# Kernel optimization log

Hardware: AMD Instinct MI355X
Metric: run time of the kernel (lower is better)

Reference implementation:

```python
"""Interleaved hybrid decoder trunk: stick-breaking attention / chunked causal spatial-gating MLP,
each followed by a causal depthwise-conv gated FFN, DeepNorm post-LayerNorm residuals.

Inputs:  x (BATCH, SEQ, D_MODEL) float32 plus per-layer parameters (stacked by sub-layer type).
Output:  (BATCH, SEQ, D_MODEL).
Layer i uses token mixer (i mod 2): 0 = stick-breaking attention, 1 = chunked gMLP spatial gating.
"""
import jax, jax.numpy as jnp
from jax import lax

D_MODEL = 1024
BATCH = 32
SEQ = 2048
DEPTH = 4

N_MIXERS = 2
SB_HEADS = 16
SB_HEAD_DIM = D_MODEL // SB_HEADS
Q_BLOCK = 128
GMLP_WIDTH = 2 * D_MODEL
GMLP_GROUPS = 8
GMLP_CHUNK = 128
D_FF = ((8 * D_MODEL // 3 + 127) // 128) * 128
CONV_WIDTH = 3
LN_EPS = 1e-5
DEEPNORM_ALPHA = (2 * DEPTH) ** 0.25
DEEPNORM_BETA = (8 * DEPTH) ** -0.25
N_ATTN_LAYERS = (DEPTH + 1) // 2
N_GMLP_LAYERS = DEPTH // 2


def layer_norm(h, g, b):
    hf = h.astype(jnp.float32)
    mu = jnp.mean(hf, axis=-1, keepdims=True)
    var = jnp.mean(jnp.square(hf - mu), axis=-1, keepdims=True)
    y = (hf - mu) * lax.rsqrt(var + LN_EPS)
    return (y * g.astype(jnp.float32) + b.astype(jnp.float32)).astype(h.dtype)


def stick_breaking_attention(h, w_in, w_out):
    """h: (B,S,D). A[t,s] = beta_ts * prod_{s<j<t}(1-beta_tj), strictly causal, no positions."""
    B, S, _ = h.shape
    qkv = (h @ w_in).reshape(B, S, 3, SB_HEADS, SB_HEAD_DIM)
    q = jnp.transpose(qkv[:, :, 0], (0, 2, 1, 3))
    k = jnp.transpose(qkv[:, :, 1], (0, 2, 1, 3))
    v = jnp.transpose(qkv[:, :, 2], (0, 2, 1, 3))
    scale = SB_HEAD_DIM ** -0.5
    outs = []
    for blk in range(S // Q_BLOCK):
        q0 = blk * Q_BLOCK
        k_end = q0 + Q_BLOCK
        qb = q[:, :, q0:k_end]
        kb = k[:, :, :k_end]
        vb = v[:, :, :k_end]
        z = jnp.einsum('bhqd,bhkd->bhqk', qb, kb).astype(jnp.float32) * scale
        t_idx = q0 + jnp.arange(Q_BLOCK)[:, None]
        s_idx = jnp.arange(k_end)[None, :]
        causal = s_idx < t_idx
        log_beta = jax.nn.log_sigmoid(z)
        log_one_minus = jnp.where(causal, jax.nn.log_sigmoid(-z), 0.0)
        suffix = lax.cumsum(log_one_minus, axis=3, reverse=True) - log_one_minus
        a = jnp.where(causal, jnp.exp(log_beta + suffix), 0.0)
        outs.append(jnp.einsum('bhqk,bhkd->bhqd', a.astype(vb.dtype), vb))
    o = jnp.concatenate(outs, axis=2)
    o = jnp.transpose(o, (0, 2, 1, 3)).reshape(B, S, D_MODEL)
    return o @ w_out


def chunked_spatial_gating(h, w_in, ln_g, ln_b, w_s, b_s, w_out):
    """gMLP spatial gating within 128-position chunks, causal lower-triangular W_s per channel group."""
    B, S, _ = h.shape
    zz = jax.nn.gelu(h @ w_in)
    u, v = zz[..., :GMLP_WIDTH], zz[..., GMLP_WIDTH:]
    v = layer_norm(v, ln_g, ln_b)
    v = v.reshape(B, S // GMLP_CHUNK, GMLP_CHUNK, GMLP_GROUPS, GMLP_WIDTH // GMLP_GROUPS)
    tri = jnp.tril(jnp.ones((GMLP_CHUNK, GMLP_CHUNK), dtype=bool))
    w_causal = jnp.where(tri[None], w_s, 0.0).astype(v.dtype)
    s = jnp.einsum('gts,bnsgc->bntgc', w_causal, v)
    s = s + jnp.transpose(b_s, (1, 0))[None, None, :, :, None].astype(s.dtype)
    s = s.reshape(B, S, GMLP_WIDTH)
    return (u * s) @ w_out


def causal_depthwise_conv(a, w, b):
    """a: (B,S,C); w: (CONV_WIDTH,C); y[t] = sum_k w[k] * a[t-(CONV_WIDTH-1)+k] + b."""
    S = a.shape[1]
    pad = CONV_WIDTH - 1
    ap = jnp.pad(a, ((0, 0), (pad, 0), (0, 0)))
    y = b
    for tap in range(CONV_WIDTH):
        y = y + w[tap] * ap[:, tap:tap + S]
    return y


def conv_gated_ffn(h, w_up, conv_w, conv_b, w_down):
    a = h @ w_up
    a = causal_depthwise_conv(a, conv_w, conv_b)
    gate, val = a[..., :D_FF], a[..., D_FF:]
    return (jax.nn.silu(gate) * val) @ w_down


def setup_inputs(seed: int = 0) -> dict:
    key = jax.random.key(seed)
    ks = jax.random.split(key, 20)
    f32 = jnp.float32
    D, E, G, C, F = D_MODEL, GMLP_WIDTH, GMLP_GROUPS, GMLP_CHUNK, D_FF
    nrm = lambda k, shape, std: jax.random.normal(k, shape, f32) * std
    x = nrm(ks[0], (BATCH, SEQ, D), 1.0)
    attn_qk = nrm(ks[1], (N_ATTN_LAYERS, D, 2 * D), D ** -0.5)
    attn_v = nrm(ks[2], (N_ATTN_LAYERS, D, D), D ** -0.5 * DEEPNORM_BETA)
    attn_w_in = jnp.concatenate([attn_qk, attn_v], axis=-1)
    attn_w_out = nrm(ks[3], (N_ATTN_LAYERS, D, D), D ** -0.5 * DEEPNORM_BETA)
    gmlp_w_in = nrm(ks[4], (N_GMLP_LAYERS, D, 2 * E), D ** -0.5)
    gmlp_ln_g = 1.0 + nrm(ks[5], (N_GMLP_LAYERS, E), 0.02)
    gmlp_ln_b = nrm(ks[6], (N_GMLP_LAYERS, E), 0.02)
    gmlp_w_s = nrm(ks[7], (N_GMLP_LAYERS, G, C, C), C ** -0.5)
    gmlp_b_s = 1.0 + nrm(ks[8], (N_GMLP_LAYERS, G, C), 0.02)
    gmlp_w_out = nrm(ks[9], (N_GMLP_LAYERS, E, D), E ** -0.5 * DEEPNORM_BETA)
    ffn_w_up = nrm(ks[10], (DEPTH, D, 2 * F), D ** -0.5)
    ffn_conv_w = nrm(ks[11], (DEPTH, CONV_WIDTH, 2 * F), CONV_WIDTH ** -0.5)
    ffn_conv_b = nrm(ks[12], (DEPTH, 2 * F), 0.01)
    ffn_w_down = nrm(ks[13], (DEPTH, F, D), F ** -0.5 * DEEPNORM_BETA)
    ln_mix_g = 1.0 + nrm(ks[14], (DEPTH, D), 0.02)
    ln_mix_b = nrm(ks[15], (DEPTH, D), 0.02)
    ln_ffn_g = 1.0 + nrm(ks[16], (DEPTH, D), 0.02)
    ln_ffn_b = nrm(ks[17], (DEPTH, D), 0.02)
    return {"x": x, "attn_w_in": attn_w_in, "attn_w_out": attn_w_out,
            "gmlp_w_in": gmlp_w_in, "gmlp_ln_g": gmlp_ln_g, "gmlp_ln_b": gmlp_ln_b,
            "gmlp_w_s": gmlp_w_s, "gmlp_b_s": gmlp_b_s, "gmlp_w_out": gmlp_w_out,
            "ffn_w_up": ffn_w_up, "ffn_conv_w": ffn_conv_w, "ffn_conv_b": ffn_conv_b,
            "ffn_w_down": ffn_w_down, "ln_mix_g": ln_mix_g, "ln_mix_b": ln_mix_b,
            "ln_ffn_g": ln_ffn_g, "ln_ffn_b": ln_ffn_b}


def reference(x, attn_w_in, attn_w_out, gmlp_w_in, gmlp_ln_g, gmlp_ln_b, gmlp_w_s, gmlp_b_s,
              gmlp_w_out, ffn_w_up, ffn_conv_w, ffn_conv_b, ffn_w_down,
              ln_mix_g, ln_mix_b, ln_ffn_g, ln_ffn_b):
    h = x
    for i in range(DEPTH):
        j = i // N_MIXERS
        if i % N_MIXERS == 0:
            m = stick_breaking_attention(h, attn_w_in[j], attn_w_out[j])
        else:
            m = chunked_spatial_gating(h, gmlp_w_in[j], gmlp_ln_g[j], gmlp_ln_b[j],
                                       gmlp_w_s[j], gmlp_b_s[j], gmlp_w_out[j])
        h = layer_norm(DEEPNORM_ALPHA * h + m, ln_mix_g[i], ln_mix_b[i])
        f = conv_gated_ffn(h, ffn_w_up[i], ffn_conv_w[i], ffn_conv_b[i], ffn_w_down[i])
        h = layer_norm(DEEPNORM_ALPHA * h + f, ln_ffn_g[i], ln_ffn_b[i])
    return h
```

## Files before the change

kernel.hip:

```cpp
#include <hip/hip_runtime.h>
#include <hip/hip_cooperative_groups.h>
#include <cstdio>
#include <cstdint>
namespace cg = cooperative_groups;
__device__ __forceinline__ int opaque_tid() { int t = threadIdx.x; asm volatile("" : "+v"(t)); return t; }
namespace pg8 {
#define PG8_LAS __attribute__((address_space(3)))
typedef unsigned short bf16_t;
typedef short bf16x8 __attribute__((ext_vector_type(8)));
typedef float f32x4 __attribute__((ext_vector_type(4)));
typedef unsigned u32x4 __attribute__((ext_vector_type(4)));
constexpr int BM = 256, BK = 64, HALF = 128, HTB = HALF * BK * 2  , STAGE_BYTES = 8 * HTB, NXCD = 8, WGM = 8;

__host__ __device__ __forceinline__ int lds_byte(int r, int c) { const int st = (r >> 4) * 2 + (c >> 5), rr = r & 15, cc = c & 31, ob = rr * 64 + cc * 2; return st * 1024 + (ob ^ (((ob >> 9) & 1) << 5)); }
__host__ __device__ __forceinline__ void stage_rc(int b, int& R, int& C) { const int st = b / 1024, sb = b % 1024, swz = sb ^ (((sb >> 9) & 1) << 5); R = (st >> 1) * 16 + swz / 64; C = (st & 1) * 32 + (swz % 64) / 2; }
__host__ __device__ __forceinline__ int perm32(int rho) { const int n = rho >> 4, i = rho & 15; return 8 * (i >> 2) + 4 * n + (i & 3); }

struct Unit { int pm, pn; };
struct Gemm { const bf16_t* A; const bf16_t* Bt; int M, N, K; };

struct StaticOrder {
    int nM, nN, nwg, G, c, rev = 0;
    __host__ __device__ void init(int M, int N, int G_, int c_) { nM = M / BM; nN = N / BM; nwg = nM * nN; G = G_; c = c_; }
    __host__ __device__ bool next(int i, Unit& u) const {
        if ((long)i * G + c >= nwg) return false;
        const long L = (long)(rev ? (nwg / G - 1 - i) : i) * G + c;
        int wgid = (int)L; { const int q = nwg / NXCD, r = nwg % NXCD, xcd = wgid % NXCD, off = wgid / NXCD; wgid = (xcd < r ? xcd * (q + 1) : r * (q + 1) + (xcd - r) * q) + off; }
        const int nig = WGM * nN, gid = wgid / nig, fm = gid * WGM, gsz = (nM - fm) < WGM ? (nM - fm) : WGM;
        u.pm = fm + ((wgid % nig) % gsz); u.pn = (wgid % nig) / gsz; return true;
    }
    __device__ __forceinline__ void a_ready(const Unit&) const {}
    __device__ __forceinline__ void done(const Unit&) const {}
};
__device__ __forceinline__ unsigned cvt_pk_bf16(float lo, float hi) { unsigned r; asm volatile("v_cvt_pk_bf16_f32 %0, %1, %2" : "=v"(r) : "v"(lo), "v"(hi)); return r; }
typedef float f32x2 __attribute__((ext_vector_type(2)));
typedef unsigned u32x2e __attribute__((ext_vector_type(2)));
__device__ __forceinline__ float gelu_tanh(float x) {
    const float t = x * (-2.302208198f + (-0.1029432397f) * x * x);
    return x * __builtin_amdgcn_rcpf(1.0f + __builtin_amdgcn_exp2f(t));
}
struct EpiBf16 {
    static constexpr bool PERM = true, AFTER_DRAIN = false;
    bf16_t* O; int ldc; int act; int split_cols; size_t split_stride; float scale0;
    float* vst; PG8_LAS float* sl;
    __device__ __forceinline__ void operator()(const f32x4 (&acc)[2][2][4][2], const Unit& u, int wr, int wc, int fr, int fq) const {
        const int row0 = u.pm * BM + wr * 64 + fr; int colt = u.pn * BM; bf16_t* base = O;
        float sc = 1.f; if (split_cols) { const int t = colt / split_cols; base += (size_t)t * split_stride; colt -= t * split_cols; if (t == 0) sc = scale0; }
        const int col0 = colt + wc * 32 + 8 * fq;
        const bool dost = vst != nullptr && u.pn >= 8;
#pragma unroll
        for (int ai = 0; ai < 2; ++ai)
#pragma unroll
            for (int m = 0; m < 4; ++m) { bf16_t* rowp = base + (size_t)(row0 + ai * HALF + m * 16) * ldc + col0; float rs = 0.f, rq = 0.f;
#pragma unroll
                for (int bj = 0; bj < 2; ++bj) { f32x4 v0 = acc[ai][bj][m][0], v1 = acc[ai][bj][m][1];
                    if (act) { v0 = (f32x4){gelu_tanh(v0[0]), gelu_tanh(v0[1]), gelu_tanh(v0[2]), gelu_tanh(v0[3])};
                               v1 = (f32x4){gelu_tanh(v1[0]), gelu_tanh(v1[1]), gelu_tanh(v1[2]), gelu_tanh(v1[3])}; }
                    if (dost) { rs += ((v0[0] + v0[1]) + (v0[2] + v0[3])) + ((v1[0] + v1[1]) + (v1[2] + v1[3]));
                                rq += ((v0[0] * v0[0] + v0[1] * v0[1]) + (v0[2] * v0[2] + v0[3] * v0[3])) + ((v1[0] * v1[0] + v1[1] * v1[1]) + (v1[2] * v1[2] + v1[3] * v1[3])); }
                    v0 = v0 * sc; v1 = v1 * sc; u32x4 w; w.x = cvt_pk_bf16(v0[0], v0[1]); w.y = cvt_pk_bf16(v0[2], v0[3]); w.z = cvt_pk_bf16(v1[0], v1[1]); w.w = cvt_pk_bf16(v1[2], v1[3]);
                    *(u32x4*)(rowp + bj * HALF) = w; }
                if (dost) { rs += __shfl_xor(rs, 16); rs += __shfl_xor(rs, 32); rq += __shfl_xor(rq, 16); rq += __shfl_xor(rq, 32);
                    const int lrow = ai * HALF + wr * 64 + m * 16 + fr; if (fq == 0) { sl[(lrow * 4 + wc) * 2] = rs; sl[(lrow * 4 + wc) * 2 + 1] = rq; } } }
        if (dost) {
            asm volatile("s_waitcnt lgkmcnt(0)" ::: "memory"); __builtin_amdgcn_s_barrier(); asm volatile("" ::: "memory");
            const int t = opaque_tid();
            if (t < 256) { const f32x4 a = *(PG8_LAS const f32x4*)(sl + t * 8), b = *(PG8_LAS const f32x4*)(sl + t * 8 + 4);
                typedef float f32x2v __attribute__((ext_vector_type(2)));
                *(f32x2v*)(vst + ((size_t)u.pm * BM + t) * 16 + (u.pn - 8) * 2) = (f32x2v){(a[0] + a[2]) + (b[0] + b[2]), (a[1] + a[3]) + (b[1] + b[3])}; }
        }
    }
};
struct EpiRes {
    static constexpr bool PERM = false, AFTER_DRAIN = false;
    const float* base; float* out; int ldc; float alpha;
    __device__ __forceinline__ void operator()(const f32x4 (&acc)[2][2][4][2], const Unit& u, int wr, int wc, int fr, int fq) const {
        const int col0 = u.pn * BM + wc * 32 + 4 * fq;
#pragma unroll
        for (int ai = 0; ai < 2; ++ai)
#pragma unroll
            for (int m = 0; m < 4; ++m) { const size_t off = (size_t)(u.pm * BM + ai * HALF + wr * 64 + m * 16 + fr) * ldc + col0;
#pragma unroll
                for (int bj = 0; bj < 2; ++bj)
#pragma unroll
                    for (int n = 0; n < 2; ++n) { const f32x4 bs = *(const f32x4*)(base + off + bj * HALF + n * 16);
                        *(f32x4*)(out + off + bj * HALF + n * 16) = bs * alpha + acc[ai][bj][m][n]; }
                asm volatile("" ::: "memory"); }
    }
};

template <int CTRL> __device__ __forceinline__ float dpp_mov(float old, float src) {
    return __builtin_bit_cast(float, __builtin_amdgcn_update_dpp(__builtin_bit_cast(int, old), __builtin_bit_cast(int, src), CTRL, 0xf, 0xf, false));
}
struct SeqOrder {
    int G, c;
    __device__ bool next(int i, Unit& u) const { if (i >= 22) return false; int it, step;
        if (i < 16) { it = c + G * (i >> 3); step = i & 7; } else { const int v = 6 * c + (i - 16); it = 512 + (v >> 3); step = v & 7; }
        u.pn = it >> 5; u.pm = 8 * (it & 31) + step; return true; }
    __device__ __forceinline__ void a_ready(const Unit&) const {}
    __device__ __forceinline__ void done(const Unit&) const {}
};
struct EpiConv {
    static constexpr bool PERM = true, AFTER_DRAIN = false;
    bf16_t* O; const float* cw; const float* cb; PG8_LAS unsigned char* hl; int ldo, ncol2, nfeat; float* ht;
    __device__ __forceinline__ void operator()(const f32x4 (&acc)[2][2][4][2], const Unit& u, int wr, int wc, int fr, int fq) const {
        const int lcol = wc * 32 + 8 * fq;
        { const int t = opaque_tid();
          if (t < 256) { const int p = t >> 5, ch = t & 31, pp = p & 3; const float* src = (pp < 3 ? cw + pp * ncol2 : cb) + (p >> 2) * nfeat + 128 * u.pn + 4 * ch;
              *(PG8_LAS f32x4*)(hl + 10240 + (p * 128 + 4 * ch) * 4) = *(const f32x4*)src; } }
        float* const htu = ht + (size_t)(u.pm * 22 + u.pn) * 1024;
        if (fr >= 14) {
#pragma unroll
            for (int ai = 0; ai < 2; ++ai) { const int k = 2 * ai + wr;
                if (k < 3) { PG8_LAS unsigned char* hp = hl + k * 2048 + (fr - 14) * 1024 + lcol * 4;
#pragma unroll
                    for (int bj = 0; bj < 2; ++bj)
#pragma unroll
                        for (int n = 0; n < 2; ++n) *(PG8_LAS f32x4*)(hp + bj * 512 + n * 16) = acc[ai][bj][3][n]; }
                else {
#pragma unroll
                    for (int bj = 0; bj < 2; ++bj)
#pragma unroll
                        for (int n = 0; n < 2; ++n) *(f32x4*)(htu + (2 + fr - 14) * 256 + bj * 128 + lcol + 4 * n) = acc[ai][bj][3][n]; } }
        }
        if (wr == 0 && fr < 2) {
#pragma unroll
            for (int bj = 0; bj < 2; ++bj)
#pragma unroll
                for (int n = 0; n < 2; ++n) *(f32x4*)(htu + fr * 256 + bj * 128 + lcol + 4 * n) = acc[0][bj][0][n];
        }
        asm volatile("s_waitcnt lgkmcnt(0)" ::: "memory"); __builtin_amdgcn_s_barrier(); asm volatile("" ::: "memory");
#pragma unroll
        for (int n = 0; n < 2; ++n) {
            const int f = 128 * u.pn + lcol + 4 * n;
            PG8_LAS const float* const wl = (PG8_LAS const float*)(hl + 10240) + lcol + 4 * n;
            const f32x4 wg0 = *(PG8_LAS const f32x4*)(wl), wg1 = *(PG8_LAS const f32x4*)(wl + 128), wg2 = *(PG8_LAS const f32x4*)(wl + 256), bg = *(PG8_LAS const f32x4*)(wl + 384);
            const f32x4 wv0 = *(PG8_LAS const f32x4*)(wl + 512), wv1 = *(PG8_LAS const f32x4*)(wl + 640), wv2 = *(PG8_LAS const f32x4*)(wl + 768), bv = *(PG8_LAS const f32x4*)(wl + 896);
#pragma unroll
            for (int ai = 0; ai < 2; ++ai) {
                const int k = 2 * ai + wr;
                const int rslot = k > 0 ? k - 1 : 0;
                PG8_LAS const unsigned char* hp = hl + rslot * 2048 + (lcol + 4 * n) * 4;
                f32x4 hg2 = *(PG8_LAS const f32x4*)hp, hv2 = *(PG8_LAS const f32x4*)(hp + 512), hg1 = *(PG8_LAS const f32x4*)(hp + 1024), hv1 = *(PG8_LAS const f32x4*)(hp + 1536);
                if (k == 0) { hg2 = (f32x4){0.f, 0.f, 0.f, 0.f}; hv2 = hg2; hg1 = hg2; hv1 = hg2; }
#pragma unroll
                for (int m = 0; m < 4; ++m) {
                    float r[4];
#pragma unroll
                    for (int e = 0; e < 4; ++e) {
                        const float xg = acc[ai][0][m][n][e], xv = acc[ai][1][m][n][e];
                        float o1g, o2g, o1v, o2v;
                        if (m == 0) { o1g = hg1[e]; o2g = fr == 0 ? hg2[e] : hg1[e]; o1v = hv1[e]; o2v = fr == 0 ? hv2[e] : hv1[e]; }
                        else { const float pgv = acc[ai][0][m > 0 ? m - 1 : 0][n][e], pvv = acc[ai][1][m > 0 ? m - 1 : 0][n][e];
                            o1g = dpp_mov<0x121>(pgv, pgv); o2g = dpp_mov<0x122>(pgv, pgv); o1v = dpp_mov<0x121>(pvv, pvv); o2v = dpp_mov<0x122>(pvv, pvv); }
                        const float p1g = dpp_mov<0x111>(o1g, xg), p2g = dpp_mov<0x112>(o2g, xg), p1v = dpp_mov<0x111>(o1v, xv), p2v = dpp_mov<0x112>(o2v, xv);
                        const float yg = bg[e] + wg2[e] * xg + wg1[e] * p1g + wg0[e] * p2g;
                        const float yv = bv[e] + wv2[e] * xv + wv1[e] * p1v + wv0[e] * p2v;
                        r[e] = yg * __builtin_amdgcn_rcpf(1.0f + __builtin_amdgcn_exp2f(-1.4426950408889634f * yg)) * yv;
                    }
                    u32x2e w; w.x = cvt_pk_bf16(r[0], r[1]); w.y = cvt_pk_bf16(r[2], r[3]);
                    *(u32x2e*)(O + (size_t)(u.pm * BM + ai * HALF + wr * 64 + m * 16 + fr) * ldo + f) = w;
                }
            }
        }
    }
};

struct EpiResLn {
    static constexpr bool PERM = false, AFTER_DRAIN = false;
    const unsigned short* base16; int isbf; float* out; float* st; const float* cg; const float* cbeta; bf16_t* hb; unsigned short* hf; unsigned* gcnt; unsigned tgt0; int last; PG8_LAS unsigned char* xl; int rev;
    static constexpr int ldc = 1024; static constexpr float alpha = 1.681792830507429f, eps = 1e-5f;
    typedef _Float16 h16x2 __attribute__((ext_vector_type(2)));
    __device__ __forceinline__ f32x4 dec(u32x2e w) const {
        if (isbf) return (f32x4){__uint_as_float(w.x << 16), __uint_as_float(w.x & 0xffff0000u), __uint_as_float(w.y << 16), __uint_as_float(w.y & 0xffff0000u)};
        const float f0 = (float)__builtin_bit_cast(_Float16, (unsigned short)(w.x & 0xffffu)), f1 = (float)__builtin_bit_cast(_Float16, (unsigned short)(w.x >> 16));
        const float f2 = (float)__builtin_bit_cast(_Float16, (unsigned short)(w.y & 0xffffu)), f3 = (float)__builtin_bit_cast(_Float16, (unsigned short)(w.y >> 16));
        return (f32x4){f0, f1, f2, f3}; }
    __device__ __forceinline__ void operator()(f32x4 (&acc)[2][2][4][2], const Unit& u, int wr, int wc, int fr, int fq) const {
        asm volatile("" : "+v"(fr), "+v"(fq));
        typedef float f32x2s __attribute__((ext_vector_type(2)));
        PG8_LAS float* const sl = (PG8_LAS float*)xl; PG8_LAS float* const gl = (PG8_LAS float*)(xl + 8192);
        const int col0 = u.pn * BM + wc * 32 + 4 * fq, lc0 = wc * 32 + 4 * fq;
        { const int t = opaque_tid();
          if (t < 128) { const int which = t >> 6, c4 = 4 * (t & 63); *(PG8_LAS f32x4*)(gl + which * 256 + c4) = *(const f32x4*)((which ? cbeta : cg) + u.pn * BM + c4); } }
        u32x2e nb[4];
        { const size_t off = ((size_t)u.pm * BM + wr * 64 + fr) * ldc + col0;
#pragma unroll
          for (int q = 0; q < 4; ++q) nb[q] = *(const u32x2e*)(base16 + off + (q >> 1) * HALF + (q & 1) * 16); }
#pragma unroll
        for (int i = 0; i < 8; ++i) { const int ai = i >> 2, m = i & 3; const int lrow = ai * HALF + wr * 64 + m * 16 + fr;
            u32x2e cur[4];
#pragma unroll
            for (int q = 0; q < 4; ++q) cur[q] = nb[q];
            if (i < 7) { const int lr2 = ((i + 1) >> 2) * HALF + wr * 64 + ((i + 1) & 3) * 16 + fr; const size_t off2 = ((size_t)u.pm * BM + lr2) * ldc + col0;
#pragma unroll
                for (int q = 0; q < 4; ++q) nb[q] = *(const u32x2e*)(base16 + off2 + (q >> 1) * HALF + (q & 1) * 16); }
            asm volatile("" ::: "memory");
            float rsum = 0.f, rq = 0.f;
#pragma unroll
            for (int q = 0; q < 4; ++q) { const int bj = q >> 1, n = q & 1;
                const f32x4 y = dec(cur[q]) * alpha + acc[ai][bj][m][n];
                acc[ai][bj][m][n] = y;
                rsum += (y[0] + y[1]) + (y[2] + y[3]); rq += (y[0] * y[0] + y[1] * y[1]) + (y[2] * y[2] + y[3] * y[3]); }
            rsum += __shfl_xor(rsum, 16); rsum += __shfl_xor(rsum, 32); rq += __shfl_xor(rq, 16); rq += __shfl_xor(rq, 32);
            if (fq == 0) { sl[(lrow * 4 + wc) * 2] = rsum; sl[(lrow * 4 + wc) * 2 + 1] = rq; }
            asm volatile("" ::: "memory"); }
        asm volatile("s_waitcnt lgkmcnt(0)" ::: "memory"); __builtin_amdgcn_s_barrier(); asm volatile("" ::: "memory");
        const int t = opaque_tid();
        if (t < 256) { const f32x4 a = *(PG8_LAS const f32x4*)(sl + t * 8), b = *(PG8_LAS const f32x4*)(sl + t * 8 + 4);
            const float ssum = (a[0] + a[2]) + (b[0] + b[2]), ssq = (a[1] + a[3]) + (b[1] + b[3]);
            __hip_atomic_store((unsigned long long*)(st + ((size_t)u.pm * BM + t) * 8 + u.pn * 2), ((unsigned long long)__float_as_uint(ssq) << 32) | __float_as_uint(ssum), __ATOMIC_RELAXED, __HIP_MEMORY_SCOPE_AGENT); }
        asm volatile("s_waitcnt vmcnt(0) lgkmcnt(0)" ::: "memory"); __builtin_amdgcn_s_barrier(); asm volatile("" ::: "memory");
        if (t == 0) {
            unsigned* const ctr = gcnt + 64 * (blockIdx.x & 7); const unsigned target = tgt0 + 32u * (unsigned)((rev ? 3 - ((u.pm >> 3) & 3) : ((u.pm >> 3) & 3)) + 1);
            __hip_atomic_fetch_add(ctr, 1u, __ATOMIC_RELAXED, __HIP_MEMORY_SCOPE_AGENT);
            while (__hip_atomic_load(ctr, __ATOMIC_RELAXED, __HIP_MEMORY_SCOPE_AGENT) < target) __builtin_amdgcn_s_sleep(1);
        }
        __builtin_amdgcn_s_barrier(); asm volatile("" ::: "memory");
        if (t < 256) { const size_t row = (size_t)u.pm * BM + t;
            float s = 0.f, q = 0.f;
#pragma unroll
            for (int k4 = 0; k4 < 4; ++k4) { const unsigned long long w = __hip_atomic_load((const unsigned long long*)(st + row * 8 + 2 * k4), __ATOMIC_RELAXED, __HIP_MEMORY_SCOPE_AGENT);
                s += __uint_as_float((unsigned)w); q += __uint_as_float((unsigned)(w >> 32)); }
            const float mean = s * (1.f / 1024.f), rstd = 1.f / sqrtf(q * (1.f / 1024.f) - mean * mean + eps);
            *(PG8_LAS f32x2s*)(sl + 2 * t) = (f32x2s){mean, rstd}; }
        asm volatile("s_waitcnt lgkmcnt(0)" ::: "memory"); __builtin_amdgcn_s_barrier(); asm volatile("" ::: "memory");
#pragma unroll
        for (int i = 0; i < 8; ++i) { const int ai = i >> 2, m = i & 3; const int lrow = ai * HALF + wr * 64 + m * 16 + fr; const size_t off = ((size_t)u.pm * BM + lrow) * ldc + col0;
            const f32x2s mr = *(PG8_LAS const f32x2s*)(sl + 2 * lrow);
#pragma unroll
            for (int q = 0; q < 4; ++q) { const int bj = q >> 1, n = q & 1;
                const f32x4 g4 = *(PG8_LAS const f32x4*)(gl + lc0 + bj * HALF + n * 16), b4 = *(PG8_LAS const f32x4*)(gl + 256 + lc0 + bj * HALF + n * 16);
                const f32x4 o = (acc[ai][bj][m][n] - mr.x) * mr.y * g4 + b4;
                if (last) *(f32x4*)(out + off + bj * HALF + n * 16) = o;
                else { u32x2e w; w.x = cvt_pk_bf16(o[0], o[1]); w.y = cvt_pk_bf16(o[2], o[3]); *(u32x2e*)(hb + off + bj * HALF + n * 16) = w;
                    const h16x2 ha = {(_Float16)o[0], (_Float16)o[1]}, hc = {(_Float16)o[2], (_Float16)o[3]};
                    u32x2e w2; w2.x = __builtin_bit_cast(unsigned, ha); w2.y = __builtin_bit_cast(unsigned, hc); *(u32x2e*)(hf + off + bj * HALF + n * 16) = w2; } }
            asm volatile("" ::: "memory"); }
    }
};

template <class Epi, class Sched, bool ALIGN_EPI = false, bool SP2 = false>
__device__ __forceinline__ void gemm_phase(PG8_LAS unsigned char* lds, const Gemm g, const Sched& S, const Epi& E) {
    const int tid = opaque_tid(), wid = __builtin_amdgcn_readfirstlane(tid >> 6), lane = tid & 63, wr = wid >> 2, wc = wid & 3, fr = lane & 15, fq = lane >> 4;
    const int K = g.K, nt = K / BK;
    unsigned voffA[2], voffB[2];
#pragma unroll
    for (int i = 0; i < 2; ++i) { int R, C; stage_rc(tid * 16 + i * 8192, R, C); const int Rb = Epi::PERM ? ((R & ~31) + perm32(R & 31)) : R;
        voffA[i] = (unsigned)(R * K + C) * 2u; voffB[i] = (unsigned)(Rb * K + C) * 2u; }
    const size_t kstep = (size_t)(BK * 2);
    const size_t hstep = (size_t)HALF * K * 2;
    const size_t tstep = 2 * hstep;
    const unsigned ldsw = (unsigned)wid * 1024u;
    const int aoff = lds_byte(wr * 64 + fr, fq * 8), boff = lds_byte(wc * 32 + fr, fq * 8);
#define PG8_SA(b, h) (((b) * 2 + (h)) * HTB)
#define PG8_SB(b, h) ((4 + (b) * 2 + (h)) * HTB)
#define PG8_STAGE(bufoff, gbase, voff) do { _Pragma("unroll") for (int _i = 0; _i < 2; ++_i) \
        __builtin_amdgcn_global_load_lds((const unsigned*)((const char*)(gbase) + (voff)[_i]), (PG8_LAS unsigned*)(lds + (bufoff) + ldsw + _i * 8192), 16, 0, 0); } while (0)
#define PG8_LDA(dst, b, h) do { _Pragma("unroll") for (int m = 0; m < 4; ++m) _Pragma("unroll") for (int k = 0; k < 2; ++k) dst[m][k] = *(const PG8_LAS bf16x8*)(lds + PG8_SA(b, h) + aoff + m * 2048 + k * 1024); } while (0)
#define PG8_LDB(dst, b, h) do { _Pragma("unroll") for (int n = 0; n < 2; ++n) _Pragma("unroll") for (int k = 0; k < 2; ++k) dst[n][k] = *(const PG8_LAS bf16x8*)(lds + PG8_SB(b, h) + boff + n * 2048 + k * 1024); } while (0)
#define PG8_MMA(ai, bj, At, Bt) do { __builtin_amdgcn_s_setprio(1); _Pragma("unroll") for (int m = 0; m < 4; ++m) _Pragma("unroll") for (int n = 0; n < 2; ++n) _Pragma("unroll") for (int k = 0; k < 2; ++k) \
        acc[ai][bj][m][n] = __builtin_amdgcn_mfma_f32_16x16x32_bf16(Bt[n][k], At[m][k], acc[ai][bj][m][n], 0, 0, 0); __builtin_amdgcn_s_setprio(0); } while (0)
#define PG8_WAIT_V(n) asm volatile("s_waitcnt vmcnt(" #n ")" ::: "memory")
#define PG8_WAIT_L(n) asm volatile("s_waitcnt lgkmcnt(" #n ")" ::: "memory")
#define PG8_BAR __builtin_amdgcn_s_barrier()
#define PG8_SCHED __builtin_amdgcn_sched_barrier(0)
    Unit cur, nxt; int ui = 0;
    if (!S.next(0, cur)) return;
    f32x4 acc[2][2][4][2];
#pragma unroll
    for (int a = 0; a < 2; ++a)
#pragma unroll
        for (int b = 0; b < 2; ++b)
#pragma unroll
            for (int m = 0; m < 4; ++m)
#pragma unroll
                for (int n = 0; n < 2; ++n) acc[a][b][m][n] = (f32x4){0.f, 0.f, 0.f, 0.f};
    bf16x8 At[4][2], B0[2][2], B1[2][2];
    const char* cA = (const char*)g.A + (size_t)cur.pm * tstep; const char* cB = (const char*)g.Bt + (size_t)cur.pn * tstep;
    S.a_ready(cur);
    if constexpr (SP2) {
        PG8_STAGE(PG8_SB(0, 0), cB, voffB); PG8_STAGE(PG8_SB(0, 1), cB + hstep, voffB); PG8_STAGE(PG8_SA(0, 0), cA, voffA); PG8_STAGE(PG8_SA(0, 1), cA + hstep, voffA);
        if (wr == 1) PG8_BAR;
        PG8_WAIT_V(2); PG8_BAR;
        PG8_STAGE(PG8_SB(1, 0), cB + kstep, voffB); PG8_STAGE(PG8_SA(1, 0), cA + kstep, voffA); PG8_STAGE(PG8_SB(1, 1), cB + hstep + kstep, voffB);
        PG8_WAIT_V(6); PG8_BAR;
    } else {
        PG8_STAGE(PG8_SB(0, 0), cB, voffB); PG8_STAGE(PG8_SA(0, 0), cA, voffA); PG8_STAGE(PG8_SB(0, 1), cB + hstep, voffB); PG8_STAGE(PG8_SA(0, 1), cA + hstep, voffA);
        if (wr == 1) PG8_BAR;
        PG8_WAIT_V(4); PG8_BAR;
        PG8_STAGE(PG8_SB(1, 0), cB + kstep, voffB); PG8_STAGE(PG8_SA(1, 0), cA + kstep, voffA); PG8_STAGE(PG8_SB(1, 1), cB + hstep + kstep, voffB);
        PG8_WAIT_V(6); PG8_BAR;
    }
    for (;;) {
        const bool has_next = S.next(ui + 1, nxt);
// ... 74 lines not shown
constexpr size_t WS_MS = 110 * MiB;
constexpr size_t WS_CTL = 107 * MiB;
constexpr size_t WS_ST = 108 * MiB;
constexpr size_t WS_HB = 112 * MiB;
constexpr size_t WS_R = 240 * MiB;
constexpr size_t WS_Q = WS_R, WS_K = WS_R + 128 * MiB, WS_V = WS_R + 256 * MiB, WS_O = WS_R + 384 * MiB;
constexpr size_t WS_ZZ = WS_R, WS_GT = WS_R + 512 * MiB;
constexpr size_t WS_HT = WS_R + 400 * MiB;
constexpr size_t WS_G = WS_R;
constexpr size_t WS_VST = 1008 * MiB;
constexpr size_t WS_END = 1012 * MiB;

constexpr int LDS_BYTES = 147456;

#define LAS __attribute__((address_space(3)))
typedef unsigned short bf16;
typedef unsigned u32x4 __attribute__((ext_vector_type(4)));
typedef unsigned u32x2 __attribute__((ext_vector_type(2)));
typedef float f32x4 __attribute__((ext_vector_type(4)));
typedef float f32x16 __attribute__((ext_vector_type(16)));
typedef short bf16x8 __attribute__((ext_vector_type(8)));
typedef short s16x4 __attribute__((ext_vector_type(4)));

__device__ __forceinline__ unsigned pk2(float lo, float hi) { return pg8::cvt_pk_bf16(lo, hi); }
__device__ __forceinline__ float bflo(unsigned w) { return __uint_as_float(w << 16); }
__device__ __forceinline__ float bfhi(unsigned w) { return __uint_as_float(w & 0xffff0000u); }
__device__ __forceinline__ float wave_sum(float v) {
#pragma unroll
    for (int o = 1; o < 64; o <<= 1) v += __shfl_xor(v, o);
    return v;
}
__device__ __forceinline__ s16x4 vtr(LAS const unsigned char* p) { return __builtin_bit_cast(s16x4, __builtin_amdgcn_ds_read_tr16_b64_v4i16((LAS s16x4*)p)); }

__device__ __forceinline__ void transpose_item(const float* W, int K, int N, bf16* WT, int perm, LAS float* scr, int item, int lane) {
    const int nblk = N / 32, kb = item / nblk, nb = item % nblk, k0 = 64 * kb, n0 = 32 * nb;
    int r0 = n0;
    if (perm) { const int bj = n0 / FF, f0 = n0 - bj * FF; r0 = (f0 >> 7) * 256 + bj * 128 + (f0 & 127); }
#pragma unroll 8
    for (int i = 0; i < 32; ++i) { const int kk = 2 * i + (lane >> 5); scr[kk * 33 + (lane & 31)] = W[(size_t)(k0 + kk) * N + n0 + (lane & 31)]; }
    asm volatile("s_waitcnt lgkmcnt(0)" ::: "memory");
    const int c = lane & 7;
#pragma unroll
    for (int j = 0; j < 4; ++j) { const int n = (lane >> 3) + 8 * j; const LAS float* s = scr + (8 * c) * 33 + n;
        u32x4 o; o.x = pk2(s[0 * 33], s[1 * 33]); o.y = pk2(s[2 * 33], s[3 * 33]); o.z = pk2(s[4 * 33], s[5 * 33]); o.w = pk2(s[6 * 33], s[7 * 33]);
        *(u32x4*)(WT + (size_t)(r0 + n) * K + k0 + 8 * c) = o; }
    asm volatile("s_waitcnt lgkmcnt(0)" ::: "memory");
}

struct Args { const float* in[17]; float* out; unsigned char* ws; };

__device__ __forceinline__ void ln_apply(const float* Y, float* Yo, bf16* HB, const float* st, float* ms, const float* gam, const float* bet, int gw, int ngw, int lane) {
    f32x4 g4[4], b4[4];
#pragma unroll
    for (int j = 0; j < 4; ++j) { g4[j] = ((const f32x4*)gam)[lane + 64 * j]; b4[j] = ((const f32x4*)bet)[lane + 64 * j]; }
    for (int m = gw; m < NTOK; m += ngw) {
        const f32x4* yr = (const f32x4*)(Y + (size_t)m * DM) + lane;
        f32x4 v[4];
#pragma unroll
        for (int j = 0; j < 4; ++j) v[j] = yr[64 * j];
        const f32x4 a = *(const f32x4*)(st + (size_t)m * 8), b = *(const f32x4*)(st + (size_t)m * 8 + 4);
        const float s = (a[0] + a[2]) + (b[0] + b[2]), q = (a[1] + a[3]) + (b[1] + b[3]);
        const float mean = s * (1.f / DM), rstd = 1.f / sqrtf(q * (1.f / DM) - mean * mean + LN_EPS);
        if (lane == 0) { ms[(size_t)m * 2] = mean; ms[(size_t)m * 2 + 1] = rstd; }
        u32x2* o8 = (u32x2*)(HB + (size_t)m * DM) + lane;
#pragma unroll
        for (int j = 0; j < 4; ++j) { const f32x4 o = (v[j] - mean) * rstd * g4[j] + b4[j]; if (Yo) ((f32x4*)(Yo + (size_t)m * DM) + lane)[64 * j] = o; u32x2 w; w.x = pk2(o.x, o.y); w.y = pk2(o.z, o.w); o8[64 * j] = w; }
    }
}

__device__ __forceinline__ void ffn_fix_phase(const float* HT, bf16* Gb, const float* cw, const float* cb, int cu, int G, int tid) {
    const int sub = tid >> 6, r = (tid >> 5) & 1, f = (tid & 31) * 4;
    for (int up = cu * 8 + sub; up < 224 * 22; up += G * 8) {
        const int pn = up % 22, pq = up / 22, pm = pq + pq / 7 + 1;
        const float* hc = HT + (size_t)(pm * 22 + pn) * 1024; const float* hp = HT + (size_t)((pm - 1) * 22 + pn) * 1024;
        f32x4 y[2];
#pragma unroll
        for (int hh = 0; hh < 2; ++hh) { const int c = hh * 128 + f; const int F = hh * FF + 128 * pn + f;
// ... 184 lines not shown
        __hip_atomic_fetch_add(ctr, 1u, __ATOMIC_RELAXED, __HIP_MEMORY_SCOPE_AGENT);
        while (__hip_atomic_load(ctr, __ATOMIC_RELAXED, __HIP_MEMORY_SCOPE_AGENT) < target) __builtin_amdgcn_s_sleep(1);
        __builtin_amdgcn_fence(__ATOMIC_ACQUIRE, "agent");
        asm volatile("s_waitcnt vmcnt(0)" ::: "memory");
    }
    __syncthreads();
}
#define GSYNC() do { bar_target += (unsigned)G; gbar(bar_ctr, bar_target); if (PROBE == 7) { bar_target += (unsigned)G; gbar(bar_ctr, bar_target); } } while (0)
__global__ void __launch_bounds__(512, 2) fwd_kernel(Args args) {
    extern __shared__ __attribute__((aligned(16))) unsigned char lds_raw[];
    cg::grid_group grid = cg::this_grid();
    LAS unsigned char* lds = (LAS unsigned char*)lds_raw;
    const int G = gridDim.x, cu = blockIdx.x, ngw = G * 8;
    unsigned char* ws = args.ws;
    const float* x = args.in[0];
    float* out = args.out;
    bf16* HB = (bf16*)(ws + WS_HB);
    unsigned* bar_ctr = (unsigned*)(ws + WS_CTL); unsigned bar_target = 0u;
    if (cu == 0 && threadIdx.x < 8) __hip_atomic_store((unsigned*)(ws + WS_CTL + 8192) + 64 * threadIdx.x, 0u, __ATOMIC_RELAXED, __HIP_MEMORY_SCOPE_AGENT);
    if (cu == 0 && threadIdx.x == 0) __hip_atomic_store(bar_ctr, 0u, __ATOMIC_RELAXED, __HIP_MEMORY_SCOPE_AGENT);

    for (int rep = 0; rep < (PROBE == 8 ? 2 : 1); ++rep) {
        const int tid = opaque_tid(), lane = tid & 63, wave = __builtin_amdgcn_readfirstlane(tid >> 6), gw = cu * 8 + wave;
        LAS float* scr = (LAS float*)(lds + wave * 16384);
        for (int mat = 0; mat < 16; ++mat) {
            const float* W; bf16* WT; int K, N, perm = 0;
            if (mat < 2)       { W = args.in[1] + (size_t)mat * DM * 3072;        WT = (bf16*)(ws + WS_ATTN_IN) + (size_t)mat * 3072 * DM;        K = DM; N = 3072; }
            else if (mat < 4)  { W = args.in[2] + (size_t)(mat - 2) * DM * DM;    WT = (bf16*)(ws + WS_ATTN_OUT) + (size_t)(mat - 2) * DM * DM;   K = DM; N = DM; }
            else if (mat < 6)  { W = args.in[3] + (size_t)(mat - 4) * DM * 4096;  WT = (bf16*)(ws + WS_GMLP_IN) + (size_t)(mat - 4) * 4096 * DM;  K = DM; N = 4096; }
            else if (mat < 8)  { W = args.in[8] + (size_t)(mat - 6) * GW * DM;    WT = (bf16*)(ws + WS_GMLP_OUT) + (size_t)(mat - 6) * DM * GW;   K = GW; N = DM; }
            else if (mat < 12) { W = args.in[9] + (size_t)(mat - 8) * DM * FF2;   WT = (bf16*)(ws + WS_FFN_UP) + (size_t)(mat - 8) * FF2 * DM;    K = DM; N = FF2; perm = 1; }
            else               { W = args.in[12] + (size_t)(mat - 12) * FF * DM;  WT = (bf16*)(ws + WS_FFN_DOWN) + (size_t)(mat - 12) * DM * FF;  K = FF; N = DM; }
            const int nitems = (K / 64) * (N / 32);
            for (int it = gw; it < nitems; it += ngw) transpose_item(W, K, N, WT, perm, scr, it, lane);
        }
        { const float* wsrc = args.in[6]; bf16* wd = (bf16*)(ws + WS_WS);
          for (int i = cu * 512 + tid; i < 2 * GG * GC * GC; i += G * 512) { const int s = i & 127, t = (i >> 7) & 127; const float v = (s <= t) ? wsrc[i] : 0.f; wd[i] = (bf16)(pk2(v, v) & 0xffffu); } }
        for (int m = gw; m < NTOK; m += ngw) {
            const f32x4* xr = (const f32x4*)(x + (size_t)m * DM) + lane; u32x2* o8 = (u32x2*)(HB + (size_t)m * DM) + lane;
#pragma unroll
            for (int j = 0; j < 4; ++j) { const f32x4 v = xr[64 * j]; u32x2 w; w.x = pk2(v.x, v.y); w.y = pk2(v.z, v.w); o8[64 * j] = w;
                typedef _Float16 h16x2 __attribute__((ext_vector_type(2))); const h16x2 ha = {(_Float16)v.x, (_Float16)v.y}, hc = {(_Float16)v.z, (_Float16)v.w};
                u32x2 w2; w2.x = __builtin_bit_cast(unsigned, ha); w2.y = __builtin_bit_cast(unsigned, hc); ((u32x2*)((unsigned short*)out + (size_t)m * DM) + lane)[64 * j] = w2; }
        }
    }
    grid.sync();

    int dir = 0;
    for (int layer = 0; layer < DEPTH; ++layer) {
        const int j = layer >> 1, mixer = layer & 1;
        for (int step = 0; step < 2; ++step) {
            if (step == 0) {
                pg8::Gemm g; pg8::EpiBf16 E;
                if (mixer == 0) { g = pg8::Gemm{HB, (const bf16*)(ws + WS_ATTN_IN) + (size_t)j * 3072 * DM, NTOK, 3072, DM};
                    E = pg8::EpiBf16{(bf16*)(ws + WS_Q), DM, 0, DM, (size_t)NTOK * DM, 0.125f, nullptr, nullptr}; }
                else { g = pg8::Gemm{HB, (const bf16*)(ws + WS_GMLP_IN) + (size_t)j * 4096 * DM, NTOK, 4096, DM};
                    E = pg8::EpiBf16{(bf16*)(ws + WS_ZZ), 4096, 1, 0, 0, 1.f, (float*)(ws + WS_VST), (LAS float*)(lds + 131072)}; }
                pg8::StaticOrder S; S.rev = dir; dir ^= 1; S.init(g.M, g.N, G, cu);
                for (int rep = 0; rep < (PROBE == 1 ? 2 : 1); ++rep)
                pg8::gemm_phase<pg8::EpiBf16, pg8::StaticOrder, true, true>(lds, g, S, E);
            } else {
                pg8::Gemm g{HB, (const bf16*)(ws + WS_FFN_UP) + (size_t)layer * FF2 * DM, NTOK, FF2, DM};
                pg8::EpiConv E{(bf16*)(ws + WS_G), args.in[10] + (size_t)layer * 3 * FF2, args.in[11] + (size_t)layer * FF2, lds + 131072, FF, FF2, FF, (float*)(ws + WS_HT)};
                pg8::StaticOrder S; S.rev = dir; dir ^= 1; S.init(g.M, g.N, G, cu);
                for (int rep = 0; rep < (PROBE == 4 ? 2 : 1); ++rep)
                pg8::gemm_phase<pg8::EpiConv, pg8::StaticOrder, true, true>(lds, g, S, E);
                GSYNC();
                ffn_fix_phase((const float*)(ws + WS_HT), (bf16*)(ws + WS_G), args.in[10] + (size_t)layer * 3 * FF2, args.in[11] + (size_t)layer * FF2, cu, G, opaque_tid());
            }
            GSYNC();
            if (step == 0) {
                for (int rep = 0; rep < (((PROBE == 2 && mixer == 0) || (PROBE == 3 && mixer == 1)) ? 2 : 1); ++rep)
                if (mixer == 0) attn_phase(lds, (const bf16*)(ws + WS_Q), (const bf16*)(ws + WS_K), (const bf16*)(ws + WS_V), (bf16*)(ws + WS_O), cu, G, dir);
                else spatial_phase(lds, (const bf16*)(ws + WS_ZZ), (bf16*)(ws + WS_GT), (const bf16*)(ws + WS_WS) + (size_t)j * GG * GC * GC, args.in[7] + j * GG * GC, args.in[4] + j * GW, args.in[5] + j * GW, (const float*)(ws + WS_VST), cu, G, dir); dir ^= 1;
                GSYNC();
            }
            const int lnidx = 2 * layer + step;
            {
                pg8::Gemm g;
                if (step == 0 && mixer == 0) g = pg8::Gemm{(const bf16*)(ws + WS_O), (const bf16*)(ws + WS_ATTN_OUT) + (size_t)j * DM * DM, NTOK, DM, DM};
                else if (step == 0) g = pg8::Gemm{(const bf16*)(ws + WS_GT), (const bf16*)(ws + WS_GMLP_OUT) + (size_t)j * DM * GW, NTOK, DM, GW};
                else g = pg8::Gemm{(const bf16*)(ws + WS_G), (const bf16*)(ws + WS_FFN_DOWN) + (size_t)layer * DM * FF, NTOK, DM, FF};
                const int pl = (lnidx - 1) >> 1;
                const float* pgam = lnidx == 0 ? nullptr : (((lnidx - 1) & 1) ? args.in[15] : args.in[13]) + pl * DM;
                const float* pbet = lnidx == 0 ? nullptr : (((lnidx - 1) & 1) ? args.in[16] : args.in[14]) + pl * DM;
                const float* cgam = (step == 0 ? args.in[13] : args.in[15]) + layer * DM;
                const float* cbet = (step == 0 ? args.in[14] : args.in[16]) + layer * DM;
                const bool lastln = lnidx == 2 * DEPTH - 1;
                pg8::EpiResLn E{lastln ? (const unsigned short*)HB : (const unsigned short*)out, lastln ? 1 : 0, out, (float*)(ws + WS_ST), cgam, cbet, HB, (unsigned short*)out,
                                (unsigned*)(ws + WS_CTL + 8192), 128u * (unsigned)lnidx, lastln ? 1 : 0, lds + 131072, dir};
                pg8::StaticOrder S; S.rev = dir; dir ^= 1; S.init(g.M, g.N, G, cu);
                if (PROBE == 9) { pg8::EpiBf16 E0{(bf16*)(ws + WS_R + (step == 1 ? 512 * MiB : 0)), DM, 0, 0, 0, 1.f};
                    pg8::gemm_phase<pg8::EpiBf16, pg8::StaticOrder, true, true>(lds, g, S, E0); }
                pg8::gemm_phase<pg8::EpiResLn, pg8::StaticOrder, true, true>(lds, g, S, E);
            }
            if (lnidx != 2 * DEPTH - 1) GSYNC();
        }
    }
}

extern "C" void kernel_launch(void* const* d_in, const int* in_sizes, int n_in, void* d_out, int out_size, void* d_ws, size_t ws_size, hipStream_t stream) {
    static int grid = 0;
    if (grid == 0) {
        if (n_in != 17 || out_size != NTOK * DM || ws_size < WS_END) { fprintf(stderr, "kernel_launch: unexpected shapes (n_in %d, out %d, ws %zu)\n", n_in, out_size, ws_size); grid = -1; return; }
        int dev = 0, cus = 0, per_cu = 0;
        hipGetDevice(&dev);
        hipDeviceGetAttribute(&cus, hipDeviceAttributeMultiprocessorCount, dev);
        if (hipFuncSetAttribute((const void*)fwd_kernel, hipFuncAttributeMaxDynamicSharedMemorySize, LDS_BYTES) != hipSuccess) { fprintf(stderr, "kernel_launch: hipFuncSetAttribute failed\n"); grid = -1; return; }
        if (hipOccupancyMaxActiveBlocksPerMultiprocessor(&per_cu, (const void*)fwd_kernel, 512, LDS_BYTES) != hipSuccess || per_cu < 1) { fprintf(stderr, "kernel_launch: occupancy query says %d\n", per_cu); per_cu = 1; }
        (void)hipGetLastError();
        grid = cus * per_cu;
        fprintf(stderr, "kernel_launch: grid %d (cus %d x %d)\n", grid, cus, per_cu);
        if (grid != 256) { fprintf(stderr, "kernel_launch: the fused LayerNorm epilogue's group barrier is laid out for a 256-workgroup grid; nothing launched\n"); grid = -1; return; }
    }
    if (grid < 0) return;
    Args a{};
    for (int i = 0; i < 17; ++i) a.in[i] = (const float*)d_in[i];
    a.out = (float*)d_out; a.ws = (unsigned char*)d_ws;
    void* kargs[] = {&a};
    hipError_t e = hipLaunchCooperativeKernel((const void*)fwd_kernel, dim3(grid), dim3(512), kargs, LDS_BYTES, stream);
    if (e != hipSuccess) fprintf(stderr, "cooperative launch failed: %s (grid %d)\n", hipGetErrorString(e), grid);
}
// ... 1 lines not shown
```

Before: 9.072 ms.

## Use fp16 activations for input GEMMs and drop duplicate bf16 hidden-state copy

The QKV, gMLP-in and FFN-up GEMMs now run fp16 MFMA on fp16 weights and an fp16 hidden state. The residual LayerNorm epilogue and the prologue therefore write a single fp16 copy of the hidden state instead of both a bf16 and an fp16 copy. The residual base is read from that same buffer. This cuts one store stream per LayerNorm epilogue and in the prologue, but changes numerics to fp16 range and precision for those matmuls and for the residual base.

```diff
diff --git a/kernel.hip b/kernel.hip
--- a/kernel.hip
+++ b/kernel.hip
@@ -34,13 +34,19 @@
 };
 __device__ __forceinline__ unsigned cvt_pk_bf16(float lo, float hi) { unsigned r; asm volatile("v_cvt_pk_bf16_f32 %0, %1, %2" : "=v"(r) : "v"(lo), "v"(hi)); return r; }
 typedef float f32x2 __attribute__((ext_vector_type(2)));
+typedef _Float16 f16x8 __attribute__((ext_vector_type(8)));
+template <bool F16> __device__ __forceinline__ f32x4 mma16(bf16x8 a, bf16x8 b, f32x4 c) {
+    if constexpr (F16) return __builtin_amdgcn_mfma_f32_16x16x32_f16(__builtin_bit_cast(f16x8, a), __builtin_bit_cast(f16x8, b), c, 0, 0, 0);
+    else return __builtin_amdgcn_mfma_f32_16x16x32_bf16(a, b, c, 0, 0, 0);
+}
+__device__ __forceinline__ unsigned cvt_pk_f16(float lo, float hi) { typedef _Float16 h2 __attribute__((ext_vector_type(2))); const h2 v = {(_Float16)lo, (_Float16)hi}; return __builtin_bit_cast(unsigned, v); }
 typedef unsigned u32x2e __attribute__((ext_vector_type(2)));
 __device__ __forceinline__ float gelu_tanh(float x) {
     const float t = x * (-2.302208198f + (-0.1029432397f) * x * x);
     return x * __builtin_amdgcn_rcpf(1.0f + __builtin_amdgcn_exp2f(t));
 }
 struct EpiBf16 {
-    static constexpr bool PERM = true, AFTER_DRAIN = false;
+    static constexpr bool PERM = true, AFTER_DRAIN = false, F16 = true;
     bf16_t* O; int ldc; int act; int split_cols; size_t split_stride; float scale0;
     float* vst; PG8_LAS float* sl;
     __device__ __forceinline__ void operator()(const f32x4 (&acc)[2][2][4][2], const Unit& u, int wr, int wc, int fr, int fq) const {
@@ -72,7 +78,7 @@
     }
 };
 struct EpiRes {
-    static constexpr bool PERM = false, AFTER_DRAIN = false;
+    static constexpr bool PERM = false, AFTER_DRAIN = false, F16 = false;
     const float* base; float* out; int ldc; float alpha;
     __device__ __forceinline__ void operator()(const f32x4 (&acc)[2][2][4][2], const Unit& u, int wr, int wc, int fr, int fq) const {
         const int col0 = u.pn * BM + wc * 32 + 4 * fq;
@@ -101,7 +107,7 @@
     __device__ __forceinline__ void done(const Unit&) const {}
 };
 struct EpiConv {
-    static constexpr bool PERM = true, AFTER_DRAIN = false;
+    static constexpr bool PERM = true, AFTER_DRAIN = false, F16 = true;
     bf16_t* O; const float* cw; const float* cb; PG8_LAS unsigned char* hl; int ldo, ncol2, nfeat; float* ht;
     __device__ __forceinline__ void operator()(const f32x4 (&acc)[2][2][4][2], const Unit& u, int wr, int wc, int fr, int fq) const {
         const int lcol = wc * 32 + 8 * fq;
@@ -167,7 +173,7 @@
 };
 
 struct EpiResLn {
-    static constexpr bool PERM = false, AFTER_DRAIN = false;
+    static constexpr bool PERM = false, AFTER_DRAIN = false, F16 = false;
     const unsigned short* base16; int isbf; float* out; float* st; const float* cg; const float* cbeta; bf16_t* hb; unsigned short* hf; unsigned* gcnt; unsigned tgt0; int last; PG8_LAS unsigned char* xl; int rev;
     static constexpr int ldc = 1024; static constexpr float alpha = 1.681792830507429f, eps = 1e-5f;
     typedef _Float16 h16x2 __attribute__((ext_vector_type(2)));
@@ -233,9 +239,7 @@
                 const f32x4 g4 = *(PG8_LAS const f32x4*)(gl + lc0 + bj * HALF + n * 16), b4 = *(PG8_LAS const f32x4*)(gl + 256 + lc0 + bj * HALF + n * 16);
                 const f32x4 o = (acc[ai][bj][m][n] - mr.x) * mr.y * g4 + b4;
                 if (last) *(f32x4*)(out + off + bj * HALF + n * 16) = o;
-                else { u32x2e w; w.x = cvt_pk_bf16(o[0], o[1]); w.y = cvt_pk_bf16(o[2], o[3]); *(u32x2e*)(hb + off + bj * HALF + n * 16) = w;
-                    const h16x2 ha = {(_Float16)o[0], (_Float16)o[1]}, hc = {(_Float16)o[2], (_Float16)o[3]};
-                    u32x2e w2; w2.x = __builtin_bit_cast(unsigned, ha); w2.y = __builtin_bit_cast(unsigned, hc); *(u32x2e*)(hf + off + bj * HALF + n * 16) = w2; } }
+                else { u32x2e w2; w2.x = cvt_pk_f16(o[0], o[1]); w2.y = cvt_pk_f16(o[2], o[3]); *(u32x2e*)(hf + off + bj * HALF + n * 16) = w2; } }
             asm volatile("" ::: "memory"); }
     }
 };
@@ -260,7 +264,7 @@
 #define PG8_LDA(dst, b, h) do { _Pragma("unroll") for (int m = 0; m < 4; ++m) _Pragma("unroll") for (int k = 0; k < 2; ++k) dst[m][k] = *(const PG8_LAS bf16x8*)(lds + PG8_SA(b, h) + aoff + m * 2048 + k * 1024); } while (0)
 #define PG8_LDB(dst, b, h) do { _Pragma("unroll") for (int n = 0; n < 2; ++n) _Pragma("unroll") for (int k = 0; k < 2; ++k) dst[n][k] = *(const PG8_LAS bf16x8*)(lds + PG8_SB(b, h) + boff + n * 2048 + k * 1024); } while (0)
 #define PG8_MMA(ai, bj, At, Bt) do { __builtin_amdgcn_s_setprio(1); _Pragma("unroll") for (int m = 0; m < 4; ++m) _Pragma("unroll") for (int n = 0; n < 2; ++n) _Pragma("unroll") for (int k = 0; k < 2; ++k) \
-        acc[ai][bj][m][n] = __builtin_amdgcn_mfma_f32_16x16x32_bf16(Bt[n][k], At[m][k], acc[ai][bj][m][n], 0, 0, 0); __builtin_amdgcn_s_setprio(0); } while (0)
+        acc[ai][bj][m][n] = mma16<Epi::F16>(Bt[n][k], At[m][k], acc[ai][bj][m][n]); __builtin_amdgcn_s_setprio(0); } while (0)
 #define PG8_WAIT_V(n) asm volatile("s_waitcnt vmcnt(" #n ")" ::: "memory")
 #define PG8_WAIT_L(n) asm volatile("s_waitcnt lgkmcnt(" #n ")" ::: "memory")
 #define PG8_BAR __builtin_amdgcn_s_barrier()
@@ -401,7 +405,7 @@
 }
 __device__ __forceinline__ s16x4 vtr(LAS const unsigned char* p) { return __builtin_bit_cast(s16x4, __builtin_amdgcn_ds_read_tr16_b64_v4i16((LAS s16x4*)p)); }
 
-__device__ __forceinline__ void transpose_item(const float* W, int K, int N, bf16* WT, int perm, LAS float* scr, int item, int lane) {
+__device__ __forceinline__ void transpose_item(const float* W, int K, int N, bf16* WT, int perm, int f16, LAS float* scr, int item, int lane) {
     const int nblk = N / 32, kb = item / nblk, nb = item % nblk, k0 = 64 * kb, n0 = 32 * nb;
     int r0 = n0;
     if (perm) { const int bj = n0 / FF, f0 = n0 - bj * FF; r0 = (f0 >> 7) * 256 + bj * 128 + (f0 & 127); }
@@ -411,7 +415,8 @@
     const int c = lane & 7;
 #pragma unroll
     for (int j = 0; j < 4; ++j) { const int n = (lane >> 3) + 8 * j; const LAS float* s = scr + (8 * c) * 33 + n;
-        u32x4 o; o.x = pk2(s[0 * 33], s[1 * 33]); o.y = pk2(s[2 * 33], s[3 * 33]); o.z = pk2(s[4 * 33], s[5 * 33]); o.w = pk2(s[6 * 33], s[7 * 33]);
+        u32x4 o; if (f16) { o.x = pg8::cvt_pk_f16(s[0 * 33], s[1 * 33]); o.y = pg8::cvt_pk_f16(s[2 * 33], s[3 * 33]); o.z = pg8::cvt_pk_f16(s[4 * 33], s[5 * 33]); o.w = pg8::cvt_pk_f16(s[6 * 33], s[7 * 33]); }
+        else { o.x = pk2(s[0 * 33], s[1 * 33]); o.y = pk2(s[2 * 33], s[3 * 33]); o.z = pk2(s[4 * 33], s[5 * 33]); o.w = pk2(s[6 * 33], s[7 * 33]); }
         *(u32x4*)(WT + (size_t)(r0 + n) * K + k0 + 8 * c) = o; }
     asm volatile("s_waitcnt lgkmcnt(0)" ::: "memory");
 }
@@ -662,16 +667,14 @@
             else if (mat < 12) { W = args.in[9] + (size_t)(mat - 8) * DM * FF2;   WT = (bf16*)(ws + WS_FFN_UP) + (size_t)(mat - 8) * FF2 * DM;    K = DM; N = FF2; perm = 1; }
             else               { W = args.in[12] + (size_t)(mat - 12) * FF * DM;  WT = (bf16*)(ws + WS_FFN_DOWN) + (size_t)(mat - 12) * DM * FF;  K = FF; N = DM; }
             const int nitems = (K / 64) * (N / 32);
-            for (int it = gw; it < nitems; it += ngw) transpose_item(W, K, N, WT, perm, scr, it, lane);
+            for (int it = gw; it < nitems; it += ngw) transpose_item(W, K, N, WT, perm, (mat < 2 || mat == 4 || mat == 5 || (mat >= 8 && mat < 12)) ? 1 : 0, scr, it, lane);
         }
         { const float* wsrc = args.in[6]; bf16* wd = (bf16*)(ws + WS_WS);
           for (int i = cu * 512 + tid; i < 2 * GG * GC * GC; i += G * 512) { const int s = i & 127, t = (i >> 7) & 127; const float v = (s <= t) ? wsrc[i] : 0.f; wd[i] = (bf16)(pk2(v, v) & 0xffffu); } }
         for (int m = gw; m < NTOK; m += ngw) {
             const f32x4* xr = (const f32x4*)(x + (size_t)m * DM) + lane; u32x2* o8 = (u32x2*)(HB + (size_t)m * DM) + lane;
 #pragma unroll
-            for (int j = 0; j < 4; ++j) { const f32x4 v = xr[64 * j]; u32x2 w; w.x = pk2(v.x, v.y); w.y = pk2(v.z, v.w); o8[64 * j] = w;
-                typedef _Float16 h16x2 __attribute__((ext_vector_type(2))); const h16x2 ha = {(_Float16)v.x, (_Float16)v.y}, hc = {(_Float16)v.z, (_Float16)v.w};
-                u32x2 w2; w2.x = __builtin_bit_cast(unsigned, ha); w2.y = __builtin_bit_cast(unsigned, hc); ((u32x2*)((unsigned short*)out + (size_t)m * DM) + lane)[64 * j] = w2; }
+            for (int j = 0; j < 4; ++j) { const f32x4 v = xr[64 * j]; u32x2 w; w.x = pg8::cvt_pk_f16(v.x, v.y); w.y = pg8::cvt_pk_f16(v.z, v.w); o8[64 * j] = w; }
         }
     }
     grid.sync();
@@ -717,7 +720,7 @@
                 const float* cgam = (step == 0 ? args.in[13] : args.in[15]) + layer * DM;
                 const float* cbet = (step == 0 ? args.in[14] : args.in[16]) + layer * DM;
                 const bool lastln = lnidx == 2 * DEPTH - 1;
-                pg8::EpiResLn E{lastln ? (const unsigned short*)HB : (const unsigned short*)out, lastln ? 1 : 0, out, (float*)(ws + WS_ST), cgam, cbet, HB, (unsigned short*)out,
+                pg8::EpiResLn E{(const unsigned short*)HB, 0, out, (float*)(ws + WS_ST), cgam, cbet, HB, (unsigned short*)HB,
                                 (unsigned*)(ws + WS_CTL + 8192), 128u * (unsigned)lnidx, lastln ? 1 : 0, lds + 131072, dir};
                 pg8::StaticOrder S; S.rev = dir; dir ^= 1; S.init(g.M, g.N, G, cu);
                 if (PROBE == 9) { pg8::EpiBf16 E0{(bf16*)(ws + WS_R + (step == 1 ? 512 * MiB : 0)), DM, 0, 0, 0, 1.f};
```

Result: no change. 8.949 ms, median of 2 (-1.4%).
